# Optimization experiments

Measured on AMD Instinct MI355X. Metric: run time of the kernel, lower is better.

Reference implementation:

```python
"""Hybrid decoder trunk: DEPTH macaron layers alternating two token-mixing layouts.

Even layers: one combined input projection whose columns are split into
  (A) sliding-window grouped-query attention (window 128) with learned per-head
      attention sinks, QK-RMSNorm and rotary positions, computed in banded blocks;
  (B) a causal multi-scale pooling mixer (trailing means over 2/4/8/16 positions
      minus the token, per-group linear map, per-channel scale).
  The two outputs are concatenated and passed through one output projection.
Odd layers: (C) HGRN2 gated linear recurrence with state expansion, computed
  chunkwise, with a per-layer learned forget-gate lower bound that grows with depth.
Every layer: x += 1/2 SwiGLU(norm x); x += mixer(norm x); x += 1/2 SwiGLU(norm x).

Inputs:  x (BATCH, SEQ, D_MODEL) float32, positions (SEQ,) int32, parameters.
Output:  (BATCH, SEQ, D_MODEL).
"""
import jax, jax.numpy as jnp
from jax import lax

D_MODEL = 1024
BATCH = 32
SEQ = 2048
DEPTH = 4

N_EVEN = (DEPTH + 1) // 2
N_ODD = DEPTH // 2

ATT_HEADS = 8
ATT_KV_HEADS = 2
ATT_HEAD_DIM = 64
WINDOW = 128
ROPE_THETA = 10000.0
ATT_WIDTH = ATT_HEADS * ATT_HEAD_DIM
KV_WIDTH = ATT_KV_HEADS * ATT_HEAD_DIM
POOL_WINDOWS = (2, 4, 8, 16)
POOL_GROUP = 128
POOL_WIDTH = POOL_GROUP * len(POOL_WINDOWS)
AB_IN = ATT_WIDTH + 2 * KV_WIDTH + POOL_WIDTH
AB_OUT = ATT_WIDTH + POOL_WIDTH
HGRN_EXPAND = 128
HGRN_HEADS = D_MODEL // HGRN_EXPAND
HGRN_DK = HGRN_EXPAND
HGRN_DV = D_MODEL // HGRN_HEADS
HGRN_KWIDTH = HGRN_HEADS * HGRN_DK
HGRN_VWIDTH = HGRN_HEADS * HGRN_DV
HGRN_IN = 2 * HGRN_KWIDTH + 2 * HGRN_VWIDTH
HGRN_CHUNK = 32
D_FF = 2816
NORM_EPS = 1e-6
GATE_EPS = 1e-6


def rms_norm(x, gain):
    xf = x.astype(jnp.float32)
    y = xf * lax.rsqrt(jnp.mean(xf * xf, axis=-1, keepdims=True) + NORM_EPS)
    return (y * gain.astype(jnp.float32)).astype(x.dtype)


def swiglu(x, w_gate, w_up, w_down):
    return (jax.nn.silu(x @ w_gate) * (x @ w_up)) @ w_down


def rope(x, positions):
    half = x.shape[-1] // 2
    inv_freq = ROPE_THETA ** (-jnp.arange(half, dtype=jnp.float32) / half)
    ang = positions.astype(jnp.float32)[:, None] * inv_freq[None, :]
    cos = jnp.cos(ang)[None, :, None, :]
    sin = jnp.sin(ang)[None, :, None, :]
    xf = x.astype(jnp.float32)
    x1, x2 = xf[..., :half], xf[..., half:]
    return jnp.concatenate([x1 * cos - x2 * sin, x2 * cos + x1 * sin], axis=-1).astype(x.dtype)


def sliding_window_attention(q, k, v, sinks):
    B, T, H, d = q.shape
    nb = T // WINDOW
    G = H // ATT_KV_HEADS
    qb = q.reshape(B, nb, WINDOW, ATT_KV_HEADS, G, d).transpose(1, 0, 2, 3, 4, 5)

    def band_keys(a):
        ab = a.reshape(B, nb, WINDOW, ATT_KV_HEADS, d)
        prev = jnp.pad(ab, ((0, 0), (1, 0), (0, 0), (0, 0), (0, 0)))[:, :nb]
        return jnp.concatenate([prev, ab], axis=2).transpose(1, 0, 2, 3, 4)

    k_win, v_win = band_keys(k), band_keys(v)
    r = jnp.arange(WINDOW)[:, None]
    c = jnp.arange(2 * WINDOW)[None, :]
    rel = WINDOW + r - c
    band = (rel >= 0) & (rel < WINDOW)
    sink = sinks.astype(jnp.float32).reshape(ATT_KV_HEADS, G)[None, :, :, None, None]
    scale = d ** -0.5

    def block(args):
        qi, ki, vi, idx = args
        s = jnp.einsum('bqkgd,bskd->bkgqs', qi.astype(jnp.float32), ki.astype(jnp.float32)) * scale
        mask = band & ((c >= WINDOW) | (idx > 0))
        s = jnp.where(mask, s, -jnp.inf)
        m = jnp.maximum(jnp.max(s, axis=-1, keepdims=True), sink)
        p = jnp.where(mask, jnp.exp(s - m), 0.0)
        denom = jnp.sum(p, axis=-1, keepdims=True) + jnp.exp(sink - m)
        o = jnp.einsum('bkgqs,bskd->bqkgd', p / denom, vi.astype(jnp.float32))
        return o.astype(qi.dtype)

    out = lax.map(block, (qb, k_win, v_win, jnp.arange(nb)))
    return out.transpose(1, 0, 2, 3, 4, 5).reshape(B, T, H * d)


def multiscale_pool(u, w_pool, pool_scale):
    T = u.shape[1]
    uf = u.astype(jnp.float32)
    cs = jnp.cumsum(uf, axis=1)
    count = jnp.arange(1, T + 1, dtype=jnp.float32)[None, :, None]
    outs = []
    for gi, w in enumerate(POOL_WINDOWS):
        sl = slice(gi * POOL_GROUP, (gi + 1) * POOL_GROUP)
        cg = cs[..., sl]
        lag = jnp.pad(cg, ((0, 0), (w, 0), (0, 0)))[:, :T]
        mean = (cg - lag) / jnp.minimum(count, float(w))
        outs.append((mean - uf[..., sl]).astype(u.dtype) @ w_pool[gi])
    return jnp.concatenate(outs, axis=-1) * pool_scale


def hgrn2_chunkwise(q, f_logit, v, lb):
    B, T, H, dk = q.shape
    dv = v.shape[-1]
    C = HGRN_CHUNK
    nc = T // C
    lbf = lb.astype(jnp.float32).reshape(H, dk)
    z = f_logit.astype(jnp.float32)
    sig = jax.nn.sigmoid(z)
    f = lbf + (1.0 - lbf) * sig
    log_f = jnp.log(jnp.maximum(f, GATE_EPS))
    key = 1.0 - f
    qf = jax.nn.silu(q.astype(jnp.float32))

    def to_chunks(a):
        return a.reshape(B, nc, C, H, a.shape[-1]).swapaxes(0, 1)

    causal = jnp.tril(jnp.ones((C, C), dtype=bool))[None, :, :, None, None]

    def step(S, inp):
        qc, kc, gc, vc = inp
        Gc = jnp.cumsum(gc, axis=1)
        o_inter = jnp.einsum('bchk,bhkv->bchv', qc * jnp.exp(Gc), S)
        diff = jnp.where(causal, Gc[:, :, None] - Gc[:, None, :], 0.0)
        decay = jnp.where(causal, jnp.exp(diff), 0.0)
        scores = jnp.einsum('bthk,btshk,bshk->bhts', qc, decay, kc)
        o_intra = jnp.einsum('bhts,bshv->bthv', scores, vc)
        G_last = Gc[:, -1]
        S = jnp.exp(G_last)[..., None] * S + jnp.einsum(
            'bshk,bshv->bhkv', kc * jnp.exp(G_last[:, None] - Gc), vc)
        return S, o_inter + o_intra

    S0 = jnp.zeros((B, H, dk, dv), jnp.float32)
    _, o = lax.scan(step, S0, (to_chunks(qf), to_chunks(key), to_chunks(log_f),
                               to_chunks(v.astype(jnp.float32))))
    return o.swapaxes(0, 1).reshape(B, T, H, dv)


def attn_pool_mixer(h, positions, w_in, w_out, q_gain, k_gain, sinks, w_pool, pool_scale):
    B, T, _ = h.shape
    proj = h @ w_in
    q, k, v, u = jnp.split(proj, [ATT_WIDTH, ATT_WIDTH + KV_WIDTH, ATT_WIDTH + 2 * KV_WIDTH], axis=-1)
    q = rope(rms_norm(q.reshape(B, T, ATT_HEADS, ATT_HEAD_DIM), q_gain), positions)
    k = rope(rms_norm(k.reshape(B, T, ATT_KV_HEADS, ATT_HEAD_DIM), k_gain), positions)
    v = v.reshape(B, T, ATT_KV_HEADS, ATT_HEAD_DIM)
    a = sliding_window_attention(q, k, v, sinks)
    p = multiscale_pool(u, w_pool, pool_scale)
    return jnp.concatenate([a, p], axis=-1) @ w_out


def hgrn_mixer(h, w_in, w_out, out_gain, lb):
    B, T, _ = h.shape
    proj = h @ w_in
    q, f, i, g = jnp.split(proj, [HGRN_KWIDTH, 2 * HGRN_KWIDTH, 2 * HGRN_KWIDTH + HGRN_VWIDTH], axis=-1)
    o = hgrn2_chunkwise(q.reshape(B, T, HGRN_HEADS, HGRN_DK), f.reshape(B, T, HGRN_HEADS, HGRN_DK),
                        i.reshape(B, T, HGRN_HEADS, HGRN_DV), lb)
    gate = jax.nn.sigmoid(g.reshape(B, T, HGRN_HEADS, HGRN_DV).astype(jnp.float32))
    o = rms_norm(o * gate, out_gain).astype(h.dtype).reshape(B, T, HGRN_VWIDTH)
    return o @ w_out


def setup_inputs(seed: int = 0) -> dict:
    key = jax.random.key(seed)
    ks = jax.random.split(key, 16)
    f32 = jnp.float32

    def w(k, shape, fan_in):
        return jax.random.normal(k, shape, f32) * fan_in ** -0.5

    x = jax.random.normal(ks[0], (BATCH, SEQ, D_MODEL), f32)
    positions = jnp.arange(SEQ, dtype=jnp.int32)
    norm_gains = 1.0 + 0.1 * jax.random.normal(ks[1], (DEPTH, 3, D_MODEL), f32)
    ffn_w_gate = w(ks[2], (DEPTH, 2, D_MODEL, D_FF), D_MODEL)
    ffn_w_up = w(ks[3], (DEPTH, 2, D_MODEL, D_FF), D_MODEL)
    ffn_w_down = w(ks[4], (DEPTH, 2, D_FF, D_MODEL), D_FF)
    ab_w_in = w(ks[5], (N_EVEN, D_MODEL, AB_IN), D_MODEL)
    ab_w_out = w(ks[6], (N_EVEN, AB_OUT, D_MODEL), AB_OUT)
    q_norm_gain = 1.0 + 0.1 * jax.random.normal(ks[7], (N_EVEN, ATT_HEAD_DIM), f32)
    k_norm_gain = 1.0 + 0.1 * jax.random.normal(ks[8], (N_EVEN, ATT_HEAD_DIM), f32)
    attn_sinks = 0.5 * jax.random.normal(ks[9], (N_EVEN, ATT_HEADS), f32)
    pool_w = w(ks[10], (N_EVEN, len(POOL_WINDOWS), POOL_GROUP, POOL_GROUP), POOL_GROUP)
    pool_scale = 1.0 + 0.1 * jax.random.normal(ks[11], (N_EVEN, POOL_WIDTH), f32)
    c_w_in = w(ks[12], (N_ODD, D_MODEL, HGRN_IN), D_MODEL)
    c_w_out = w(ks[13], (N_ODD, HGRN_VWIDTH, D_MODEL), HGRN_VWIDTH)
    c_out_norm_gain = 1.0 + 0.1 * jax.random.normal(ks[14], (N_ODD, HGRN_DV), f32)
    lb_logits = jax.random.normal(ks[15], (N_ODD, HGRN_KWIDTH), f32)
    return {"x": x, "positions": positions, "norm_gains": norm_gains,
            "ffn_w_gate": ffn_w_gate, "ffn_w_up": ffn_w_up, "ffn_w_down": ffn_w_down,
            "ab_w_in": ab_w_in, "ab_w_out": ab_w_out, "q_norm_gain": q_norm_gain,
            "k_norm_gain": k_norm_gain, "attn_sinks": attn_sinks, "pool_w": pool_w,
            "pool_scale": pool_scale, "c_w_in": c_w_in, "c_w_out": c_w_out,
            "c_out_norm_gain": c_out_norm_gain, "lb_logits": lb_logits}


def reference(x, positions, norm_gains, ffn_w_gate, ffn_w_up, ffn_w_down,
              ab_w_in, ab_w_out, q_norm_gain, k_norm_gain, attn_sinks, pool_w,
              pool_scale, c_w_in, c_w_out, c_out_norm_gain, lb_logits):
    P = jax.nn.softmax(lb_logits.astype(jnp.float32), axis=0)
    lower_bounds = jnp.cumsum(P, axis=0) - P[0]
    for layer in range(DEPTH):
        h = rms_norm(x, norm_gains[layer, 0])
        x = x + 0.5 * swiglu(h, ffn_w_gate[layer, 0], ffn_w_up[layer, 0], ffn_w_down[layer, 0])
        h = rms_norm(x, norm_gains[layer, 1])
        j = layer // 2
        if layer % 2 == 0:
            x = x + attn_pool_mixer(h, positions, ab_w_in[j], ab_w_out[j], q_norm_gain[j],
                                    k_norm_gain[j], attn_sinks[j], pool_w[j], pool_scale[j])
        else:
            x = x + hgrn_mixer(h, c_w_in[j], c_w_out[j], c_out_norm_gain[j], lower_bounds[j])
        h = rms_norm(x, norm_gains[layer, 2])
        x = x + 0.5 * swiglu(h, ffn_w_gate[layer, 1], ffn_w_up[layer, 1], ffn_w_down[layer, 1])
    return x
```

## Files before the change

kernel.hip:

```cpp
#include <hip/hip_runtime.h>
#include <hip/hip_cooperative_groups.h>
#include <cstdio>
namespace cg = cooperative_groups;

#ifndef REP_MIX
#define REP_MIX 1
#endif
#ifndef ONE_LAUNCH
#define ONE_LAUNCH 1
#endif

#define LAS __attribute__((address_space(3)))
typedef unsigned short bf16_t;
typedef short bf16x8 __attribute__((ext_vector_type(8)));
typedef short bf16x4 __attribute__((ext_vector_type(4)));
typedef float f32x4 __attribute__((ext_vector_type(4)));
typedef float f32x2 __attribute__((ext_vector_type(2)));
typedef unsigned u32x4 __attribute__((ext_vector_type(4)));
typedef unsigned u32x2 __attribute__((ext_vector_type(2)));
typedef _Float16 f16x2_t __attribute__((ext_vector_type(2)));
typedef _Float16 f16x4_t __attribute__((ext_vector_type(4)));
typedef _Float16 f16x8_t __attribute__((ext_vector_type(8)));

constexpr int MTOK = 65536, DM = 1024, DFF = 2816, SEQ = 2048, NB = 32;
// ... 14 lines not shown
constexpr size_t WS_ROWSS = 930 * MiB;
constexpr size_t WS_ROPE = 938 * MiB;
constexpr size_t WS_LB = 939 * MiB;
constexpr size_t WS_BAR = 940 * MiB;
constexpr size_t WS_END = 941 * MiB;

constexpr int NPHASE_K = 29;
struct Params {
    const float* x; const int* pos; const float* ng; const float* wg; const float* wu; const float* wd;
    const float* abin; const float* about; const float* qg; const float* kg; const float* sinks; const float* poolw; const float* pools;
    const float* cin; const float* cout; const float* cog; const float* lbl;
    float* out; unsigned char* ws; int lo, hi;
};

__device__ __forceinline__ float bf2f(unsigned short b) { return __uint_as_float(((unsigned)b) << 16); }
typedef __bf16 bf16x2_t __attribute__((ext_vector_type(2)));
__device__ __forceinline__ unsigned cvt_pk_bf16(float lo, float hi) { f32x2 v = {lo, hi}; bf16x2_t r = __builtin_convertvector(v, bf16x2_t); return __builtin_bit_cast(unsigned, r); }
__device__ __forceinline__ unsigned cvt_pk_f16(float lo, float hi) { f32x2 v = {lo, hi}; f16x2_t r = __builtin_convertvector(v, f16x2_t); return __builtin_bit_cast(unsigned, r); }
__device__ __forceinline__ bf16_t f2bf(float f) { return (bf16_t)(cvt_pk_bf16(f, 0.f) & 0xffffu); }
__device__ __forceinline__ bf16x8 pack8(float a0, float a1, float a2, float a3, float a4, float a5, float a6, float a7) {
    u32x4 w; w.x = cvt_pk_bf16(a0, a1); w.y = cvt_pk_bf16(a2, a3); w.z = cvt_pk_bf16(a4, a5); w.w = cvt_pk_bf16(a6, a7); return __builtin_bit_cast(bf16x8, w); }
__device__ __forceinline__ float fast_exp(float x) { return __builtin_amdgcn_exp2f(x * 1.4426950408889634f); }
__device__ __forceinline__ float fast_sigmoid(float x) { return __builtin_amdgcn_rcpf(1.0f + fast_exp(-x)); }
#define MFMA16(a, b, c) __builtin_amdgcn_mfma_f32_16x16x32_bf16((a), (b), (c), 0, 0, 0)

namespace pg8 {
constexpr int BM = 256, BK = 64, HALF = 128, HTB = HALF * BK * 2, STAGE_BYTES = 8 * HTB, NXCD = 8, WGM = 8;
__device__ __forceinline__ int lds_byte(int r, int c) { const int st = (r >> 4) * 2 + (c >> 5), rr = r & 15, cc = c & 31, ob = rr * 64 + cc * 2; return st * 1024 + (ob ^ (((ob >> 9) & 1) << 5)); }
__device__ __forceinline__ void stage_rc(int b, int& R, int& C) { const int st = b / 1024, sb = b % 1024, swz = sb ^ (((sb >> 9) & 1) << 5); R = (st >> 1) * 16 + swz / 64; C = (st & 1) * 32 + (swz % 64) / 2; }
__device__ __forceinline__ int perm32(int rho) { const int n = rho >> 4, i = rho & 15; return 8 * (i >> 2) + 4 * n + (i & 3); }
struct Unit { int pm, pn; };
struct Gemm { const bf16_t* A; const bf16_t* Bt; int M, N, K; };
struct StaticOrder {
    int nM, nN, nwg, G, c, rev;
    __device__ void init(int M, int N, int G_, int c_, int rev_ = 0) { nM = M / BM; nN = N / BM; nwg = nM * nN; G = G_; c = c_; rev = rev_; }
    __device__ bool next(int i, Unit& u) const {
        long L = (long)i * G + c; if (L >= nwg) return false;
        if (rev) L = nwg - 1 - L;
        int wgid = (int)L; { const int q = nwg / NXCD, r = nwg % NXCD, xcd = wgid % NXCD, off = wgid / NXCD; wgid = (xcd < r ? xcd * (q + 1) : r * (q + 1) + (xcd - r) * q) + off; }
        const int nig = WGM * nN, gid = wgid / nig, fm = gid * WGM, gsz = (nM - fm) < WGM ? (nM - fm) : WGM;
        u.pm = fm + ((wgid % nig) % gsz); u.pn = (wgid % nig) / gsz; return true;
    }
};

template <class Epi, bool F16 = false>
__device__ __forceinline__ void gemm_phase(LAS unsigned char* lds, const Gemm g, const StaticOrder& S, const Epi& E) {
    int tid_ = threadIdx.x; asm volatile("" : "+v"(tid_));
    const int tid = tid_, wid = __builtin_amdgcn_readfirstlane(tid >> 6), lane = tid & 63, wr = wid >> 2, wc = wid & 3, fr = lane & 15, fq = lane >> 4;
    const int K = g.K, nt = K / BK;
    unsigned voffA[2], voffB[2];
#pragma unroll
    for (int i = 0; i < 2; ++i) { int R, C; stage_rc(tid * 16 + i * 8192, R, C); const int Rb = Epi::PERM ? ((R & ~31) + perm32(R & 31)) : R;
        voffA[i] = (unsigned)(R * K + C) * 2u; voffB[i] = (unsigned)(Rb * K + C) * 2u; }
    const size_t kstep = (size_t)(BK * 2);
    const size_t hstep = (size_t)HALF * K * 2;
    const size_t tstep = 2 * hstep;
    const unsigned ldsw = (unsigned)wid * 1024u;
    const int aoff = lds_byte(wr * 64 + fr, fq * 8), boff = lds_byte(wc * 32 + fr, fq * 8);
#define PG8_SA(b, h) (((b) * 2 + (h)) * HTB)
#define PG8_SB(b, h) ((4 + (b) * 2 + (h)) * HTB)
#define PG8_STAGE(bufoff, gbase, voff) do { _Pragma("unroll") for (int _i = 0; _i < 2; ++_i) \
        __builtin_amdgcn_global_load_lds((const unsigned*)((const char*)(gbase) + (voff)[_i]), (LAS unsigned*)(lds + (bufoff) + ldsw + _i * 8192), 16, 0, 0); } while (0)
#define PG8_LDA(dst, b, h) do { _Pragma("unroll") for (int m = 0; m < 4; ++m) _Pragma("unroll") for (int k = 0; k < 2; ++k) dst[m][k] = *(const LAS bf16x8*)(lds + PG8_SA(b, h) + aoff + m * 2048 + k * 1024); } while (0)
#define PG8_LDB(dst, b, h) do { _Pragma("unroll") for (int n = 0; n < 2; ++n) _Pragma("unroll") for (int k = 0; k < 2; ++k) dst[n][k] = *(const LAS bf16x8*)(lds + PG8_SB(b, h) + boff + n * 2048 + k * 1024); } while (0)
#define PG8_MMA(ai, bj, At, Bt) do { __builtin_amdgcn_s_setprio(1); _Pragma("unroll") for (int m = 0; m < 4; ++m) _Pragma("unroll") for (int n = 0; n < 2; ++n) _Pragma("unroll") for (int k = 0; k < 2; ++k) \
        acc[ai][bj][m][n] = F16 ? __builtin_amdgcn_mfma_f32_16x16x32_f16(__builtin_bit_cast(f16x8_t, Bt[n][k]), __builtin_bit_cast(f16x8_t, At[m][k]), acc[ai][bj][m][n], 0, 0, 0) \
                                : __builtin_amdgcn_mfma_f32_16x16x32_bf16(Bt[n][k], At[m][k], acc[ai][bj][m][n], 0, 0, 0); __builtin_amdgcn_s_setprio(0); } while (0)
#define PG8_WAIT_V(n) asm volatile("s_waitcnt vmcnt(" #n ")" ::: "memory")
#define PG8_WAIT_L(n) asm volatile("s_waitcnt lgkmcnt(" #n ")" ::: "memory")
#define PG8_BAR __builtin_amdgcn_s_barrier()
#define PG8_SCHED __builtin_amdgcn_sched_barrier(0)
    Unit cur, nxt; int ui = 0;
    if (!S.next(0, cur)) return;
    f32x4 acc[2][2][4][2];
#pragma unroll
    for (int a = 0; a < 2; ++a)
#pragma unroll
        for (int b = 0; b < 2; ++b)
#pragma unroll
            for (int m = 0; m < 4; ++m)
#pragma unroll
                for (int n = 0; n < 2; ++n) acc[a][b][m][n] = (f32x4){0.f, 0.f, 0.f, 0.f};
    bf16x8 At[4][2], B0[2][2], B1[2][2];
    typename Epi::Pre pre; LAS unsigned char* const pretab = lds + 131072 + 4096;
    E.prefetch_lds(pretab, cur, wid, lane);
    const char* cA = (const char*)g.A + (size_t)cur.pm * tstep; const char* cB = (const char*)g.Bt + (size_t)cur.pn * tstep;
    PG8_STAGE(PG8_SB(0, 0), cB, voffB); PG8_STAGE(PG8_SA(0, 0), cA, voffA); PG8_STAGE(PG8_SB(0, 1), cB + hstep, voffB); PG8_STAGE(PG8_SA(0, 1), cA + hstep, voffA);
    if (wr == 1) PG8_BAR;
    PG8_WAIT_V(4); PG8_BAR;
    PG8_STAGE(PG8_SB(1, 0), cB + kstep, voffB); PG8_STAGE(PG8_SA(1, 0), cA + kstep, voffA); PG8_STAGE(PG8_SB(1, 1), cB + hstep + kstep, voffB);
    PG8_WAIT_V(6); PG8_BAR;
    for (;;) {
        const bool has_next = S.next(ui + 1, nxt);
        const char* nA = has_next ? (const char*)g.A + (size_t)nxt.pm * tstep : cA; const char* nB = has_next ? (const char*)g.Bt + (size_t)nxt.pn * tstep : cB;
        for (int t = 0; t < nt; t += 2) {
            const bool last = (t == nt - 2);
            const char* a1 = cA + (size_t)(t + 1) * kstep;
            const char* a2 = last ? nA : cA + (size_t)(t + 2) * kstep; const char* b2 = last ? nB : cB + (size_t)(t + 2) * kstep;
            const char* a3 = a2 + kstep; const char* b3 = b2 + kstep;
            PG8_LDB(B0, 0, 0); PG8_SCHED; PG8_LDA(At, 0, 0); PG8_STAGE(PG8_SA(1, 1), a1 + hstep, voffA);
            PG8_WAIT_L(8); PG8_BAR; PG8_WAIT_L(0); PG8_MMA(0, 0, At, B0); PG8_BAR; PG8_SCHED;
            PG8_LDB(B1, 0, 1); PG8_STAGE(PG8_SB(0, 0), b2, voffB);
            PG8_BAR; PG8_WAIT_L(0); PG8_MMA(0, 1, At, B1); PG8_BAR;
            PG8_LDA(At, 0, 1); PG8_STAGE(PG8_SA(0, 0), a2, voffA);
            PG8_BAR; PG8_WAIT_L(0); PG8_MMA(1, 0, At, B0); PG8_BAR; PG8_SCHED;
            PG8_STAGE(PG8_SB(0, 1), b2 + hstep, voffB);
            PG8_WAIT_V(6); PG8_BAR; PG8_MMA(1, 1, At, B1); PG8_BAR;
            PG8_LDB(B0, 1, 0); PG8_SCHED; PG8_LDA(At, 1, 0); PG8_STAGE(PG8_SA(0, 1), a2 + hstep, voffA);
            PG8_WAIT_L(8); PG8_BAR; PG8_WAIT_L(0); PG8_MMA(0, 0, At, B0); PG8_BAR; PG8_SCHED;
            PG8_LDB(B1, 1, 1); PG8_STAGE(PG8_SB(1, 0), b3, voffB);
            PG8_BAR; PG8_WAIT_L(0); PG8_MMA(0, 1, At, B1); PG8_BAR;
            PG8_LDA(At, 1, 1); PG8_STAGE(PG8_SA(1, 0), a3, voffA);
            PG8_BAR; PG8_WAIT_L(0); PG8_MMA(1, 0, At, B0); PG8_BAR; PG8_SCHED;
            PG8_STAGE(PG8_SB(1, 1), b3 + hstep, voffB);
            PG8_WAIT_V(6); PG8_BAR; PG8_MMA(1, 1, At, B1); PG8_BAR;
        }
        E.fetch_pre(pre, pretab + (ui & 1) * 1024, wr, fr);
        E(acc, pre, cur, wr, wc, fr, fq);
        if (!has_next) break;
        E.prefetch_lds(pretab + ((ui + 1) & 1) * 1024, nxt, wid, lane);
#pragma unroll
        for (int a = 0; a < 2; ++a)
#pragma unroll
            for (int b = 0; b < 2; ++b)
#pragma unroll
                for (int m = 0; m < 4; ++m)
#pragma unroll
                    for (int n = 0; n < 2; ++n) acc[a][b][m][n] = (f32x4){0.f, 0.f, 0.f, 0.f};
        cur = nxt; cA = nA; cB = nB; ++ui;
    }
    PG8_WAIT_V(0);
    if (wr == 0) PG8_BAR;
    PG8_BAR;
#undef PG8_SA
#undef PG8_SB
#undef PG8_STAGE
#undef PG8_LDA
#undef PG8_LDB
#undef PG8_MMA
#undef PG8_WAIT_V
#undef PG8_WAIT_L
#undef PG8_BAR
#undef PG8_SCHED
}
}

struct EpiSwiglu {
    static constexpr bool PERM = true;
    bf16_t* O; const unsigned* rowss;
    struct Pre { unsigned v[8]; };
    static constexpr bool LDS_PRE = true;
    __device__ __forceinline__ void prefetch_lds(LAS unsigned char* tab, const pg8::Unit& u, int wid, int lane) const {
        if (wid < 4) __builtin_amdgcn_global_load_lds((const unsigned*)(rowss + u.pm * 256 + wid * 64 + lane), (LAS unsigned*)(tab + wid * 256), 4, 0, 0); }
    __device__ __forceinline__ void fetch_pre(Pre& pre, const LAS unsigned char* tab, int wr, int fr) const {
#pragma unroll
        for (int i = 0; i < 8; ++i) pre.v[i] = ((const LAS unsigned*)tab)[(i >> 2) * 128 + wr * 64 + (i & 3) * 16 + fr]; }
    __device__ __forceinline__ void operator()(const f32x4 (&acc)[2][2][4][2], const Pre& pre, const pg8::Unit& u, int wr, int wc, int fr, int fq) const {
        const int row0 = u.pm * 256 + wr * 64 + fr, h0 = u.pn * 128 + wc * 32 + 8 * fq;
#pragma unroll
        for (int ai = 0; ai < 2; ++ai)
#pragma unroll
            for (int m = 0; m < 4; ++m) {
                const int r = row0 + ai * 128 + m * 16;
                const float rs = __builtin_amdgcn_rsqf((float)pre.v[ai * 4 + m] * (1.0f / (1024.0f * 1024.0f)) + 1e-6f);
                float o[8];
#pragma unroll
                for (int n = 0; n < 2; ++n)
#pragma unroll
                    for (int j = 0; j < 4; ++j) { const float gv = acc[ai][0][m][n][j] * rs, uv = acc[ai][1][m][n][j] * rs; o[n * 4 + j] = gv * uv * fast_sigmoid(gv); }
                u32x4 w; w.x = cvt_pk_bf16(o[0], o[1]); w.y = cvt_pk_bf16(o[2], o[3]); w.z = cvt_pk_bf16(o[4], o[5]); w.w = cvt_pk_bf16(o[6], o[7]);
                *(u32x4*)(O + (size_t)r * DFF + h0) = w;
            }
    }
};
struct EpiProj {
    static constexpr bool PERM = true;
    bf16_t* O; int ldc; const unsigned* rowss;
    struct Pre { unsigned v[8]; };
    static constexpr bool LDS_PRE = true;
    __device__ __forceinline__ void prefetch_lds(LAS unsigned char* tab, const pg8::Unit& u, int wid, int lane) const {
        if (wid < 4) __builtin_amdgcn_global_load_lds((const unsigned*)(rowss + u.pm * 256 + wid * 64 + lane), (LAS unsigned*)(tab + wid * 256), 4, 0, 0); }
    __device__ __forceinline__ void fetch_pre(Pre& pre, const LAS unsigned char* tab, int wr, int fr) const {
// ... 80 lines not shown
};

__device__ __forceinline__ void get_job(const Params& P, int id, const float*& src, bf16_t*& dst, const float*& gain, int& K, int& N, int& mode) {
    unsigned char* ws = P.ws; gain = nullptr; mode = 0;
    if (id < 16) { const int which = id >> 3, ls = id & 7, l = ls >> 1, s = ls & 1;
        src = (which ? P.wu : P.wg) + (size_t)ls * DM * DFF; dst = (bf16_t*)(ws + WS_WGU) + (size_t)ls * 2 * DFF * DM; gain = P.ng + (l * 3 + (s ? 2 : 0)) * DM; K = DM; N = DFF; mode = 1 + which; }
    else if (id < 24) { const int ls = id - 16; src = P.wd + (size_t)ls * DFF * DM; dst = (bf16_t*)(ws + WS_WDN) + (size_t)ls * DFF * DM; K = DFF; N = DM; }
    else if (id < 26) { const int j = id - 24; src = P.abin + (size_t)j * DM * AB_IN; dst = (bf16_t*)(ws + WS_WABIN) + (size_t)j * DM * AB_IN; gain = P.ng + ((2 * j) * 3 + 1) * DM; K = DM; N = AB_IN; }
    else if (id < 28) { const int j = id - 26; src = P.about + (size_t)j * DM * DM; dst = (bf16_t*)(ws + WS_WABOUT) + (size_t)j * DM * DM; K = DM; N = DM; }
    else if (id < 30) { const int j = id - 28; src = P.cin + (size_t)j * DM * HG_IN; dst = (bf16_t*)(ws + WS_WCIN) + (size_t)j * DM * HG_IN; gain = P.ng + ((2 * j + 1) * 3 + 1) * DM; K = DM; N = HG_IN; }
    else if (id < 32) { const int j = id - 30; src = P.cout + (size_t)j * DM * DM; dst = (bf16_t*)(ws + WS_WCOUT) + (size_t)j * DM * DM; K = DM; N = DM; }
    else { const int j = id - 32; src = P.poolw + (size_t)j * 128 * 128; dst = (bf16_t*)(ws + WS_POOLW) + (size_t)j * 128 * 128; K = 128; N = 128; }
}

__device__ void phase0(LAS unsigned char* lds, const Params& P) {
    int tid_ = threadIdx.x; asm volatile("" : "+v"(tid_));
    const int tid = tid_, lane = tid & 63, wave = tid >> 6, G = gridDim.x, bid = blockIdx.x;
    LAS float* tile = (LAS float*)lds;
    for (int id = 0; id < 40; ++id) {
        const float* src; bf16_t* dst; const float* gain; int K, N, mode;
        get_job(P, id, src, dst, gain, K, N, mode);
        const int ntn = N >> 6, ntiles = (K >> 6) * ntn;
        for (int t = bid; t < ntiles; t += G) {
            const int k0 = (t / ntn) << 6, n0 = (t % ntn) << 6;
#pragma unroll
            for (int p = 0; p < 2; ++p) { const int idx = p * 512 + tid, kk = idx >> 4, n4 = (idx & 15) * 4;
                f32x4 v = *(const f32x4*)(src + (size_t)(k0 + kk) * N + n0 + n4); if (gain) v *= gain[k0 + kk];
                tile[kk * 65 + n4] = v[0]; tile[kk * 65 + n4 + 1] = v[1]; tile[kk * 65 + n4 + 2] = v[2]; tile[kk * 65 + n4 + 3] = v[3]; }
            __syncthreads();
#pragma unroll
            for (int p = 0; p < 4; ++p) { const int idx = p * 512 + tid, nn = idx >> 5, kk = (idx & 31) * 2, n = n0 + nn;
                const int drow = mode == 0 ? n : ((n >> 7) * 256 + (n & 127) + (mode == 2 ? 128 : 0));
                const float w0 = tile[kk * 65 + nn], w1 = tile[(kk + 1) * 65 + nn];
                *(unsigned*)(dst + (size_t)drow * K + k0 + kk) = gain ? cvt_pk_f16(w0, w1) : cvt_pk_bf16(w0, w1); }
            __syncthreads();
        }
    }
    bf16_t* xb = (bf16_t*)(P.ws + WS_XB); unsigned* rowss = (unsigned*)(P.ws + WS_ROWSS);
    for (int row0 = (bid * 8 + wave) * 2; row0 < MTOK; row0 += G * 16) {
        f32x4 v[2][4];
#pragma unroll
        for (int rr = 0; rr < 2; ++rr)
#pragma unroll
            for (int i = 0; i < 4; ++i) v[rr][i] = ((const f32x4*)(P.x + (size_t)(row0 + rr) * DM))[lane + 64 * i];
#pragma unroll
        for (int rr = 0; rr < 2; ++rr) { float s = 0.f;
#pragma unroll
            for (int i = 0; i < 4; ++i) { const f32x4 t = v[rr][i]; s += (t[0] * t[0] + t[1] * t[1]) + (t[2] * t[2] + t[3] * t[3]);
                *(f16x4_t*)((_Float16*)P.out + (size_t)(row0 + rr) * DM + 4 * (lane + 64 * i)) = __builtin_convertvector(t, f16x4_t); }
#pragma unroll
            for (int o = 32; o >= 1; o >>= 1) s += __shfl_xor(s, o);
            if (lane == 0) rowss[row0 + rr] = (unsigned)(s * 1024.0f + 0.5f); }
    }
    for (int i = bid * 512 + tid; i < 11 * MTOK; i += G * 512) rowss[MTOK + i] = 0u;
    f32x2* rope = (f32x2*)(P.ws + WS_ROPE);
    for (int i = bid * 512 + tid; i < SEQ * 32; i += G * 512) {
        const int t = i >> 5, fi = i & 31;
        const float inv = exp2f(-(float)fi * (13.287712379549449f / 32.0f));
        const float ang = (float)P.pos[t] * inv;
        const double rev = (double)ang * 0.15915494309189535; const float fr = (float)(rev - floor(rev));
        rope[i] = (f32x2){__builtin_amdgcn_cosf(fr), __builtin_amdgcn_sinf(fr)};
    }
    float* lb = (float*)(P.ws + WS_LB);
    for (int i = bid * 512 + tid; i < 1024; i += G * 512) { const float l0 = P.lbl[i], l1 = P.lbl[1024 + i]; const float mx = fmaxf(l0, l1);
        const float e0 = expf(l0 - mx), e1 = expf(l1 - mx); const float p0 = e0 / (e0 + e1), p1 = e1 / (e0 + e1); lb[i] = p0 - p0; lb[1024 + i] = (p0 + p1) - p0; }
}

constexpr int KS_STRIDE = 72;
constexpr int VT_STRIDE = 264;
constexpr int ATT_KS_OFF = 0, ATT_VT_OFF = 256 * KS_STRIDE * 2;
constexpr int POOL_US_OFF = 0, POOL_DS_OFF = 144 * 128 * 2, POOL_W_OFF = POOL_DS_OFF + 128 * 136 * 2;

__device__ __forceinline__ void rope8r(bf16x8 a, bf16x8 c, float rs, const float* g, const f32x2* ropep, int fi0, bf16x8& r1, bf16x8& r2) {
    float o1[8], o2[8];
#pragma unroll
    for (int e = 0; e < 8; ++e) { const f32x2 cs = ropep[fi0 + e];
        const float y1 = bf2f((unsigned short)a[e]) * rs * g[fi0 + e], y2 = bf2f((unsigned short)c[e]) * rs * g[32 + fi0 + e]; o1[e] = y1 * cs.x - y2 * cs.y; o2[e] = y2 * cs.x + y1 * cs.y; }
    r1 = pack8(o1[0], o1[1], o1[2], o1[3], o1[4], o1[5], o1[6], o1[7]); r2 = pack8(o2[0], o2[1], o2[2], o2[3], o2[4], o2[5], o2[6], o2[7]);
}
__device__ __forceinline__ void rope8(bf16x8 a, bf16x8 c, float rs, const float* g, const f32x2* ropep, int fi0, LAS bf16_t* d1, LAS bf16_t* d2) {
    bf16x8 r1, r2; rope8r(a, c, rs, g, ropep, fi0, r1, r2); *(LAS bf16x8*)d1 = r1; *(LAS bf16x8*)d2 = r2;
}
__device__ void attn_pool_phase(LAS unsigned char* lds, const Params& P, int j, int rev) {
    int tid_ = threadIdx.x; asm volatile("" : "+v"(tid_));
    const int tid = tid_, lane = tid & 63, wave = __builtin_amdgcn_readfirstlane(tid >> 6), li = lane & 15, lh = lane >> 4;
    const bf16_t* proj = (const bf16_t*)(P.ws + WS_ACT);
    bf16_t* cat = (bf16_t*)(P.ws + WS_CAT);
    const f32x2* rope = (const f32x2*)(P.ws + WS_ROPE);
    const float* qg = P.qg + j * 64; const float* kg = P.kg + j * 64;
    LAS bf16_t* Ks = (LAS bf16_t*)(lds + ATT_KS_OFF); LAS bf16_t* Vt = (LAS bf16_t*)(lds + ATT_VT_OFF);
    for (int item0 = blockIdx.x; item0 < 512; item0 += gridDim.x) {
        const int item = rev ? 511 - item0 : item0;
        const int b = item >> 4, blk = item & 15; const int tok0 = b * SEQ + blk * 128;
        for (int kh = 0; kh < 2; ++kh) {
            __syncthreads();
            {
                const int key = tid >> 1, p = tid & 1; const int tpos = blk * 128 - 128 + key;
                LAS bf16_t* krow = Ks + key * KS_STRIDE;
                if (tpos >= 0) {
                    const bf16_t* kp = proj + (size_t)(b * SEQ + tpos) * AB_IN + 512 + 64 * kh;
                    const bf16x8 a0 = *(const bf16x8*)(kp + 16 * p), a1 = *(const bf16x8*)(kp + 16 * p + 8), c0 = *(const bf16x8*)(kp + 32 + 16 * p), c1 = *(const bf16x8*)(kp + 32 + 16 * p + 8);
                    float ss = 0.f;
#pragma unroll
                    for (int e = 0; e < 8; ++e) { const float u0 = bf2f((unsigned short)a0[e]), u1 = bf2f((unsigned short)a1[e]), u2 = bf2f((unsigned short)c0[e]), u3 = bf2f((unsigned short)c1[e]); ss += (u0 * u0 + u1 * u1) + (u2 * u2 + u3 * u3); }
                    ss += __shfl_xor(ss, 1);
                    const float rs = __builtin_amdgcn_rsqf(ss * (1.0f / 64.0f) + 1e-6f);
                    rope8(a0, c0, rs, kg, rope + tpos * 32, 16 * p, krow + 16 * p, krow + 32 + 16 * p);
                    asm volatile("" ::: "memory");
                    rope8(a1, c1, rs, kg, rope + tpos * 32, 16 * p + 8, krow + 16 * p + 8, krow + 32 + 16 * p + 8);
                    asm volatile("" ::: "memory");
                    const bf16_t* vp = proj + (size_t)(b * SEQ + tpos) * AB_IN + 640 + 64 * kh + 32 * p;
#pragma unroll
                    for (int q4 = 0; q4 < 4; ++q4) { const bf16x8 vv = *(const bf16x8*)(vp + 8 * q4);
#pragma unroll
                        for (int e = 0; e < 8; ++e) Vt[(32 * p + 8 * q4 + e) * VT_STRIDE + key] = (bf16_t)vv[e];
                        if (q4 & 1) asm volatile("" ::: "memory"); }
                } else {
// ... 77 lines not shown
#pragma unroll
            for (int m = 0; m < 2; ++m) {
                const float inv = 1.0f / lrow[m]; const int ql = q0 + 16 * m + li;
                bf16_t* op = cat + (size_t)(tok0 + ql) * DM + 64 * hd + 4 * lh;
#pragma unroll
                for (int dm = 0; dm < 4; ++dm) { const f32x4 o = ot[dm][m] * inv; u32x2 w; w.x = cvt_pk_bf16(o[0], o[1]); w.y = cvt_pk_bf16(o[2], o[3]); *(u32x2*)(op + 16 * dm) = w; }
            }
            }
        }
        LAS bf16_t* Us = (LAS bf16_t*)(lds + POOL_US_OFF); LAS bf16_t* Ds = (LAS bf16_t*)(lds + POOL_DS_OFF); LAS bf16_t* Wp = (LAS bf16_t*)(lds + POOL_W_OFF);
        for (int g = 0; g < 4; ++g) {
            const int w = 2 << g;
            __syncthreads();
            for (int ch = tid; ch < 144 * 16; ch += 512) { const int rr = ch >> 4, c8 = (ch & 15) * 8; const int ts = blk * 128 - 16 + rr;
                bf16x8 v = {0, 0, 0, 0, 0, 0, 0, 0};
                if (ts >= 0) v = *(const bf16x8*)(proj + (size_t)(b * SEQ + ts) * AB_IN + 768 + 128 * g + c8);
                *(LAS bf16x8*)(Us + rr * 128 + c8) = v; }
            { const bf16_t* wsrc = (const bf16_t*)(P.ws + WS_POOLW) + (size_t)(j * 4 + g) * 128 * 128;
              for (int ch = tid; ch < 128 * 16; ch += 512) { const int n = ch >> 4, c8 = (ch & 15) * 8; *(LAS bf16x8*)(Wp + n * 136 + c8) = *(const bf16x8*)(wsrc + n * 128 + c8); } }
            __syncthreads();
            { const int c = tid & 127, tq = tid >> 7; const int t0 = tq * 32;
              float s = 0.f;
              for (int jj = 0; jj < w; ++jj) s += bf2f(Us[(16 + t0 - jj) * 128 + c]);
              for (int t = t0; t < t0 + 32; ++t) {
                  const float ut = bf2f(Us[(16 + t) * 128 + c]);
                  const int cnt = min(blk * 128 + t + 1, w);
                  Ds[t * 136 + c] = f2bf(s / (float)cnt - ut);
                  if (t + 1 < t0 + 32) s += bf2f(Us[(16 + t + 1) * 128 + c]) - bf2f(Us[(16 + t + 1 - w) * 128 + c]);
              } }
            __syncthreads();
            {
                f32x4 pa[8];
#pragma unroll
                for (int nf = 0; nf < 8; ++nf) pa[nf] = (f32x4){0.f, 0.f, 0.f, 0.f};
#pragma unroll
                for (int ks = 0; ks < 4; ++ks) {
                    const bf16x8 df = *(const LAS bf16x8*)(Ds + (16 * wave + li) * 136 + 32 * ks + 8 * lh);
#pragma unroll
                    for (int nf = 0; nf < 8; ++nf) { const bf16x8 wf = *(const LAS bf16x8*)(Wp + (16 * nf + li) * 136 + 32 * ks + 8 * lh); pa[nf] = MFMA16(wf, df, pa[nf]); }
                }
                const float* psc = P.pools + j * 512 + 128 * g;
                bf16_t* op = cat + (size_t)(tok0 + 16 * wave + li) * DM + 512 + 128 * g + 4 * lh;
#pragma unroll
                for (int nf = 0; nf < 8; ++nf) { const f32x4 sc = *(const f32x4*)(psc + 16 * nf + 4 * lh); const f32x4 o = pa[nf] * sc;
                    u32x2 wv; wv.x = cvt_pk_bf16(o[0], o[1]); wv.y = cvt_pk_bf16(o[2], o[3]); *(u32x2*)(op + 16 * nf) = wv; }
            }
        }
    }
    __syncthreads();
}

constexpr int HG_A1 = 0, HG_AP = 8704, HG_BP = 17408, HG_KDT = 26112, HG_VT = 36352, HG_ST = 46592, HG_SC = 81408, HG_TOT = 83968, HG_RED = 86016;

__device__ void hgrn_phase(LAS unsigned char* lds, const Params& P, int j, int rev) {
    int tid_ = threadIdx.x; asm volatile("" : "+v"(tid_));
    const int tid = tid_, lane = tid & 63, wave = __builtin_amdgcn_readfirstlane(tid >> 6), li = lane & 15, lh = lane >> 4;
    const bf16_t* proj = (const bf16_t*)(P.ws + WS_ACT);
    bf16_t* cat = (bf16_t*)(P.ws + WS_CAT);
    LAS bf16_t* A1s = (LAS bf16_t*)(lds + HG_A1); LAS bf16_t* Aps = (LAS bf16_t*)(lds + HG_AP); LAS bf16_t* Bps = (LAS bf16_t*)(lds + HG_BP);
    LAS bf16_t* KdT = (LAS bf16_t*)(lds + HG_KDT); LAS bf16_t* VT = (LAS bf16_t*)(lds + HG_VT); LAS bf16_t* St = (LAS bf16_t*)(lds + HG_ST);
    LAS bf16_t* Sc = (LAS bf16_t*)(lds + HG_SC); LAS float* tot = (LAS float*)(lds + HG_TOT); LAS float* red = (LAS float*)(lds + HG_RED);
    const int kc = tid & 127, tg = tid >> 7;
    for (int item0 = blockIdx.x; item0 < 256; item0 += gridDim.x) {
        const int item = rev ? 255 - item0 : item0;
        const int b = item >> 3, h = item & 7;
        const float lb = ((const float*)(P.ws + WS_LB))[j * 1024 + h * 128 + kc];
        f32x4 og4 = *(const f32x4*)(P.cog + j * 128 + 16 * wave + 4 * lh);
        __syncthreads();
        for (int i = tid; i < 128 * 136 / 2; i += 512) ((LAS unsigned*)St)[i] = 0u;
        f32x4 Sacc[8];
#pragma unroll
        for (int vf = 0; vf < 8; ++vf) Sacc[vf] = (f32x4){0.f, 0.f, 0.f, 0.f};
        unsigned short rq[8], rf[8], ri[8];
        { const bf16_t* p0 = proj + (size_t)(b * SEQ + 8 * tg) * HG_IN + h * 128 + kc;
#pragma unroll
          for (int e = 0; e < 8; ++e) { rq[e] = p0[(size_t)e * HG_IN]; rf[e] = p0[(size_t)e * HG_IN + 1024]; ri[e] = p0[(size_t)e * HG_IN + 2048]; } }
        for (int c = 0; c < 64; ++c) {
            const size_t crow = (size_t)(b * SEQ + 32 * c);
            float cs[8], kk[8], qt[8];
            { float run = 0.f;
#pragma unroll
              for (int e = 0; e < 8; ++e) { const float z = bf2f(rf[e]); const float sg = fast_sigmoid(z); const float f = lb + (1.0f - lb) * sg;
                  run += __logf(fmaxf(f, 1e-6f)); cs[e] = run; kk[e] = 1.0f - f; const float qv = bf2f(rq[e]); qt[e] = qv * fast_sigmoid(qv); }
              tot[tg * 128 + kc] = run; }
            bf16x4 gt[2];
#pragma unroll
            for (int m = 0; m < 2; ++m) gt[m] = *(const bf16x4*)(proj + (crow + 16 * m + li) * HG_IN + 3072 + h * 128 + 16 * wave + 4 * lh);
            __syncthreads();
            { const float t0 = tot[kc], t1 = tot[128 + kc], t2 = tot[256 + kc], t3 = tot[384 + kc];
              const float pre = (tg > 0 ? t0 : 0.f) + (tg > 1 ? t1 : 0.f) + (tg > 2 ? t2 : 0.f);
              const float gm = t0 + t1, gl = gm + t2 + t3;
              float kd[8], vv[8];
#pragma unroll
              for (int e = 0; e < 8; ++e) { const float G = pre + cs[e]; const int t = 8 * tg + e;
                  A1s[t * 136 + kc] = f2bf(qt[e] * fast_exp(G)); Aps[t * 136 + kc] = f2bf(qt[e] * fast_exp(G - gm)); Bps[t * 136 + kc] = f2bf(kk[e] * fast_exp(gm - G));
                  kd[e] = kk[e] * fast_exp(gl - G); vv[e] = bf2f(ri[e]); }
              *(LAS bf16x8*)(KdT + kc * 40 + 8 * tg) = pack8(kd[0], kd[1], kd[2], kd[3], kd[4], kd[5], kd[6], kd[7]);
              *(LAS bf16x8*)(VT + kc * 40 + 8 * tg) = pack8(vv[0], vv[1], vv[2], vv[3], vv[4], vv[5], vv[6], vv[7]); }
            if (c + 1 < 64) { const bf16_t* p0 = proj + (crow + 32 + 8 * tg) * HG_IN + h * 128 + kc;
#pragma unroll
              for (int e = 0; e < 8; ++e) { rq[e] = p0[(size_t)e * HG_IN]; rf[e] = p0[(size_t)e * HG_IN + 1024]; ri[e] = p0[(size_t)e * HG_IN + 2048]; } }
            __syncthreads();
            float dec[4];
#pragma unroll
            for (int e = 0; e < 4; ++e) { const int k = 16 * wave + 4 * lh + e; dec[e] = fast_exp(tot[k] + tot[128 + k] + tot[256 + k] + tot[384 + k]); }
            f32x4 oacc[2] = {(f32x4){0.f, 0.f, 0.f, 0.f}, (f32x4){0.f, 0.f, 0.f, 0.f}};
#pragma unroll
            for (int ks = 0; ks < 4; ++ks) {
                const bf16x8 sf = *(const LAS bf16x8*)(St + (16 * wave + li) * 136 + 32 * ks + 8 * lh);
#pragma unroll
                for (int m = 0; m < 2; ++m) { const bf16x8 af = *(const LAS bf16x8*)(A1s + (16 * m + li) * 136 + 32 * ks + 8 * lh); oacc[m] = MFMA16(sf, af, oacc[m]); }
            }
            if (wave < 3) {
                const int sfr = (wave == 2) ? 1 : 0, tfr = (wave == 0) ? 0 : 1;
                f32x4 sa = (f32x4){0.f, 0.f, 0.f, 0.f};
#pragma unroll
                for (int ks = 0; ks < 4; ++ks) { const bf16x8 bf = *(const LAS bf16x8*)(Bps + (16 * sfr + li) * 136 + 32 * ks + 8 * lh); const bf16x8 af = *(const LAS bf16x8*)(Aps + (16 * tfr + li) * 136 + 32 * ks + 8 * lh); sa = MFMA16(bf, af, sa); }
                const int t = 16 * tfr + li;
                float sv[4];
#pragma unroll
                for (int e = 0; e < 4; ++e) { const int s = 16 * sfr + 4 * lh + e; sv[e] = (s <= t) ? sa[e] : 0.f; }
                u32x2 w; w.x = cvt_pk_bf16(sv[0], sv[1]); w.y = cvt_pk_bf16(sv[2], sv[3]); *(LAS u32x2*)(Sc + t * 40 + 16 * sfr + 4 * lh) = w;
            } else if (wave == 3) { u32x2 w; w.x = 0u; w.y = 0u; *(LAS u32x2*)(Sc + li * 40 + 16 + 4 * lh) = w; }
            __syncthreads();
            { const bf16x8 vf = *(const LAS bf16x8*)(VT + (16 * wave + li) * 40 + 8 * lh);
#pragma unroll
              for (int m = 0; m < 2; ++m) { const bf16x8 sf = *(const LAS bf16x8*)(Sc + (16 * m + li) * 40 + 8 * lh); oacc[m] = MFMA16(vf, sf, oacc[m]); } }
#pragma unroll
            for (int m = 0; m < 2; ++m) { float ss = 0.f;
#pragma unroll
                for (int e = 0; e < 4; ++e) { const float o = oacc[m][e] * fast_sigmoid(bf2f((unsigned short)gt[m][e])); oacc[m][e] = o; ss += o * o; }
                ss += __shfl_xor(ss, 16); ss += __shfl_xor(ss, 32);
                if (lh == 0) red[wave * 32 + 16 * m + li] = ss; }
            __syncthreads();
#pragma unroll
            for (int m = 0; m < 2; ++m) { const int t = 16 * m + li; float ss = 0.f;
#pragma unroll
                for (int w8 = 0; w8 < 8; ++w8) ss += red[w8 * 32 + t];
                const float rs = __builtin_amdgcn_rsqf(ss * (1.0f / 128.0f) + 1e-6f);
                const f32x4 o = oacc[m] * rs * og4; u32x2 w; w.x = cvt_pk_bf16(o[0], o[1]); w.y = cvt_pk_bf16(o[2], o[3]);
                *(u32x2*)(cat + (crow + t) * DM + h * 128 + 16 * wave + 4 * lh) = w; }
            { const bf16x8 kf = *(const LAS bf16x8*)(KdT + (16 * wave + li) * 40 + 8 * lh);
#pragma unroll
              for (int vf = 0; vf < 8; ++vf) { const bf16x8 vfr = *(const LAS bf16x8*)(VT + (16 * vf + li) * 40 + 8 * lh);
                  f32x4 s = Sacc[vf]; s[0] *= dec[0]; s[1] *= dec[1]; s[2] *= dec[2]; s[3] *= dec[3];
                  s = MFMA16(kf, vfr, s); Sacc[vf] = s;
                  u32x2 w; w.x = cvt_pk_bf16(s[0], s[1]); w.y = cvt_pk_bf16(s[2], s[3]); *(LAS u32x2*)(St + (16 * vf + li) * 136 + 16 * wave + 4 * lh) = w; } }
        }
    }
    __syncthreads();
}


__device__ __forceinline__ void grid_barrier(unsigned* bar, unsigned k) {
    asm volatile("s_waitcnt vmcnt(0)" ::: "memory");
    __syncthreads();
    if (threadIdx.x == 0) {
        const unsigned ngrp = 8u, gsz = gridDim.x / ngrp, g = blockIdx.x % ngrp;
        __builtin_amdgcn_fence(__ATOMIC_RELEASE, "agent");
        asm volatile("s_waitcnt vmcnt(0)" ::: "memory");
        const unsigned old = __hip_atomic_fetch_add(bar + 64 * g, 1u, __ATOMIC_RELAXED, __HIP_MEMORY_SCOPE_AGENT);
        if (old + 1u == gsz * k) __hip_atomic_fetch_add(bar + 64 * ngrp, 1u, __ATOMIC_RELAXED, __HIP_MEMORY_SCOPE_AGENT);
        while (__hip_atomic_load(bar + 64 * ngrp, __ATOMIC_RELAXED, __HIP_MEMORY_SCOPE_AGENT) < ngrp * k) __builtin_amdgcn_s_sleep(1);
        __builtin_amdgcn_fence(__ATOMIC_ACQUIRE, "agent");
        asm volatile("s_waitcnt vmcnt(0)" ::: "memory");
    }
    __syncthreads();
}
__global__ void __launch_bounds__(512, 2) mega(Params P) {
    extern __shared__ __attribute__((aligned(16))) unsigned char lds_raw[];
    LAS unsigned char* lds = (LAS unsigned char*)lds_raw;
    cg::grid_group grid = cg::this_grid();
    unsigned char* ws = P.ws;
    bf16_t* xb = (bf16_t*)(ws + WS_XB); bf16_t* act = (bf16_t*)(ws + WS_ACT); bf16_t* cat = (bf16_t*)(ws + WS_CAT); unsigned* rowss = (unsigned*)(ws + WS_ROWSS);
    for (int p = P.lo; p < P.hi; ++p) {
        const bf16_t* xhA = (const bf16_t*)((p > NPHASE_K - 3) ? (ws + WS_ACT + 384 * MiB) : (unsigned char*)P.out);
        if (p > P.lo) { if (P.hi > 1000000) grid.sync(); else grid_barrier((unsigned*)(ws + WS_BAR), (unsigned)(p - P.lo)); }
        if (p == 0) { phase0(lds, P); continue; }
        const int q = p - 1, layer = q / 7, step = q % 7, jj = layer >> 1; const bool even = (layer & 1) == 0;
        pg8::StaticOrder S;
        if (step == 0 || step == 5) {
            const int s = step == 0 ? 0 : 1;
            pg8::Gemm g{xhA, (const bf16_t*)(ws + WS_WGU) + (size_t)(layer * 2 + s) * 2 * DFF * DM, MTOK, 2 * DFF, DM}; S.init(MTOK, 2 * DFF, gridDim.x, blockIdx.x, p & 1);
            EpiSwiglu E{act, rowss + (size_t)(layer * 3 + (s ? 2 : 0)) * MTOK};
            pg8::gemm_phase<EpiSwiglu, true>(lds, g, S, E);
        } else if (step == 2) {
            const int N = even ? AB_IN : HG_IN;
// ... 51 lines not shown
```

Before: 11.76 ms.

## Alternate GEMM K-traversal direction per tile and relax HGRN barriers to LDS-only waits

```diff
diff --git a/kernel.hip b/kernel.hip
--- a/kernel.hip
+++ b/kernel.hip
@@ -90,7 +90,7 @@
 #pragma unroll
     for (int i = 0; i < 2; ++i) { int R, C; stage_rc(tid * 16 + i * 8192, R, C); const int Rb = Epi::PERM ? ((R & ~31) + perm32(R & 31)) : R;
         voffA[i] = (unsigned)(R * K + C) * 2u; voffB[i] = (unsigned)(Rb * K + C) * 2u; }
-    const size_t kstep = (size_t)(BK * 2);
+    const long kstep = (long)(BK * 2);
     const size_t hstep = (size_t)HALF * K * 2;
     const size_t tstep = 2 * hstep;
     const unsigned ldsw = (unsigned)wid * 1024u;
@@ -123,6 +123,7 @@
     typename Epi::Pre pre; LAS unsigned char* const pretab = lds + 131072 + 4096;
     E.prefetch_lds(pretab, cur, wid, lane);
     const char* cA = (const char*)g.A + (size_t)cur.pm * tstep; const char* cB = (const char*)g.Bt + (size_t)cur.pn * tstep;
+    int ck = (int)kstep;
     PG8_STAGE(PG8_SB(0, 0), cB, voffB); PG8_STAGE(PG8_SA(0, 0), cA, voffA); PG8_STAGE(PG8_SB(0, 1), cB + hstep, voffB); PG8_STAGE(PG8_SA(0, 1), cA + hstep, voffA);
     if (wr == 1) PG8_BAR;
     PG8_WAIT_V(4); PG8_BAR;
@@ -130,12 +131,13 @@
     PG8_WAIT_V(6); PG8_BAR;
     for (;;) {
         const bool has_next = S.next(ui + 1, nxt);
-        const char* nA = has_next ? (const char*)g.A + (size_t)nxt.pm * tstep : cA; const char* nB = has_next ? (const char*)g.Bt + (size_t)nxt.pn * tstep : cB;
+        const int nk = has_next ? -ck : ck; const int nofs = (has_next && nk < 0) ? (nt - 1) * (int)kstep : 0;
+        const char* nA = has_next ? (const char*)g.A + (size_t)nxt.pm * tstep + nofs : cA; const char* nB = has_next ? (const char*)g.Bt + (size_t)nxt.pn * tstep + nofs : cB;
         for (int t = 0; t < nt; t += 2) {
             const bool last = (t == nt - 2);
-            const char* a1 = cA + (size_t)(t + 1) * kstep;
-            const char* a2 = last ? nA : cA + (size_t)(t + 2) * kstep; const char* b2 = last ? nB : cB + (size_t)(t + 2) * kstep;
-            const char* a3 = a2 + kstep; const char* b3 = b2 + kstep;
+            const char* a1 = cA + (t + 1) * ck;
+            const char* a2 = last ? nA : cA + (t + 2) * ck; const char* b2 = last ? nB : cB + (t + 2) * ck;
+            const int k3 = last ? nk : ck; const char* a3 = a2 + k3; const char* b3 = b2 + k3;
             PG8_LDB(B0, 0, 0); PG8_SCHED; PG8_LDA(At, 0, 0); PG8_STAGE(PG8_SA(1, 1), a1 + hstep, voffA);
             PG8_WAIT_L(8); PG8_BAR; PG8_WAIT_L(0); PG8_MMA(0, 0, At, B0); PG8_BAR; PG8_SCHED;
             PG8_LDB(B1, 0, 1); PG8_STAGE(PG8_SB(0, 0), b2, voffB);
@@ -165,7 +167,7 @@
                 for (int m = 0; m < 4; ++m)
 #pragma unroll
                     for (int n = 0; n < 2; ++n) acc[a][b][m][n] = (f32x4){0.f, 0.f, 0.f, 0.f};
-        cur = nxt; cA = nA; cB = nB; ++ui;
+        cur = nxt; cA = nA; cB = nB; ck = nk; ++ui;
     }
     PG8_WAIT_V(0);
     if (wr == 0) PG8_BAR;
@@ -352,9 +354,12 @@
             for (int o = 32; o >= 1; o >>= 1) s += __shfl_xor(s, o);
             if (lane == 0) rowss[row0 + rr] = (unsigned)(s * 1024.0f + 0.5f); }
     }
-    for (int i = bid * 512 + tid; i < 11 * MTOK; i += G * 512) rowss[MTOK + i] = 0u;
+    const int gtid = bid * 512 + tid, gthr = G * 512;
+#pragma unroll 1
+    for (int base = 0; base < 11 * MTOK; base += gthr) { const int i = base + gtid; if (i < 11 * MTOK) rowss[MTOK + i] = 0u; }
     f32x2* rope = (f32x2*)(P.ws + WS_ROPE);
-    for (int i = bid * 512 + tid; i < SEQ * 32; i += G * 512) {
+#pragma unroll 1
+    for (int base = 0; base < SEQ * 32; base += gthr) { const int i = base + gtid; if (i >= SEQ * 32) break;
         const int t = i >> 5, fi = i & 31;
         const float inv = exp2f(-(float)fi * (13.287712379549449f / 32.0f));
         const float ang = (float)P.pos[t] * inv;
@@ -362,7 +367,8 @@
         rope[i] = (f32x2){__builtin_amdgcn_cosf(fr), __builtin_amdgcn_sinf(fr)};
     }
     float* lb = (float*)(P.ws + WS_LB);
-    for (int i = bid * 512 + tid; i < 1024; i += G * 512) { const float l0 = P.lbl[i], l1 = P.lbl[1024 + i]; const float mx = fmaxf(l0, l1);
+#pragma unroll 1
+    for (int base = 0; base < 1024; base += gthr) { const int i = base + gtid; if (i >= 1024) break; const float l0 = P.lbl[i], l1 = P.lbl[1024 + i]; const float mx = fmaxf(l0, l1);
         const float e0 = expf(l0 - mx), e1 = expf(l1 - mx); const float p0 = e0 / (e0 + e1), p1 = e1 / (e0 + e1); lb[i] = p0 - p0; lb[1024 + i] = (p0 + p1) - p0; }
 }
 
@@ -546,6 +552,7 @@
 
 constexpr int HG_A1 = 0, HG_AP = 8704, HG_BP = 17408, HG_KDT = 26112, HG_VT = 36352, HG_ST = 46592, HG_SC = 81408, HG_TOT = 83968, HG_RED = 86016;
 
+#define HG_BAR() do { asm volatile("s_waitcnt lgkmcnt(0)" ::: "memory"); __builtin_amdgcn_s_barrier(); asm volatile("" ::: "memory"); } while (0)
 __device__ void hgrn_phase(LAS unsigned char* lds, const Params& P, int j, int rev) {
     int tid_ = threadIdx.x; asm volatile("" : "+v"(tid_));
     const int tid = tid_, lane = tid & 63, wave = __builtin_amdgcn_readfirstlane(tid >> 6), li = lane & 15, lh = lane >> 4;
@@ -580,7 +587,7 @@
             bf16x4 gt[2];
 #pragma unroll
             for (int m = 0; m < 2; ++m) gt[m] = *(const bf16x4*)(proj + (crow + 16 * m + li) * HG_IN + 3072 + h * 128 + 16 * wave + 4 * lh);
-            __syncthreads();
+            HG_BAR();
             { const float t0 = tot[kc], t1 = tot[128 + kc], t2 = tot[256 + kc], t3 = tot[384 + kc];
               const float pre = (tg > 0 ? t0 : 0.f) + (tg > 1 ? t1 : 0.f) + (tg > 2 ? t2 : 0.f);
               const float gm = t0 + t1, gl = gm + t2 + t3;
@@ -594,7 +601,7 @@
             if (c + 1 < 64) { const bf16_t* p0 = proj + (crow + 32 + 8 * tg) * HG_IN + h * 128 + kc;
 #pragma unroll
               for (int e = 0; e < 8; ++e) { rq[e] = p0[(size_t)e * HG_IN]; rf[e] = p0[(size_t)e * HG_IN + 1024]; ri[e] = p0[(size_t)e * HG_IN + 2048]; } }
-            __syncthreads();
+            HG_BAR();
             float dec[4];
 #pragma unroll
             for (int e = 0; e < 4; ++e) { const int k = 16 * wave + 4 * lh + e; dec[e] = fast_exp(tot[k] + tot[128 + k] + tot[256 + k] + tot[384 + k]); }
@@ -616,7 +623,7 @@
                 for (int e = 0; e < 4; ++e) { const int s = 16 * sfr + 4 * lh + e; sv[e] = (s <= t) ? sa[e] : 0.f; }
                 u32x2 w; w.x = cvt_pk_bf16(sv[0], sv[1]); w.y = cvt_pk_bf16(sv[2], sv[3]); *(LAS u32x2*)(Sc + t * 40 + 16 * sfr + 4 * lh) = w;
             } else if (wave == 3) { u32x2 w; w.x = 0u; w.y = 0u; *(LAS u32x2*)(Sc + li * 40 + 16 + 4 * lh) = w; }
-            __syncthreads();
+            HG_BAR();
             { const bf16x8 vf = *(const LAS bf16x8*)(VT + (16 * wave + li) * 40 + 8 * lh);
 #pragma unroll
               for (int m = 0; m < 2; ++m) { const bf16x8 sf = *(const LAS bf16x8*)(Sc + (16 * m + li) * 40 + 8 * lh); oacc[m] = MFMA16(vf, sf, oacc[m]); } }
@@ -626,7 +633,7 @@
                 for (int e = 0; e < 4; ++e) { const float o = oacc[m][e] * fast_sigmoid(bf2f((unsigned short)gt[m][e])); oacc[m][e] = o; ss += o * o; }
                 ss += __shfl_xor(ss, 16); ss += __shfl_xor(ss, 32);
                 if (lh == 0) red[wave * 32 + 16 * m + li] = ss; }
-            __syncthreads();
+            HG_BAR();
 #pragma unroll
             for (int m = 0; m < 2; ++m) { const int t = 16 * m + li; float ss = 0.f;
 #pragma unroll
```

New measurement: 11.74 ms. About the same (-0.2%).
